# Optimization experiments

Hardware: AMD Instinct MI355X
Metric: run time of the kernel (lower is better)

## Reference

```python
"""One layer of a hybrid bidirectional encoder trunk with parallel head groups (Hymba-style).

The layer is applied with the SAME parameters to two request groups:
  x_prompt (BATCH, SEQ, D_MODEL)        -> y_prompt (BATCH, SEQ, D_MODEL)
  x_sample (DEC_BATCH, DEC_SEQ, D_MODEL) -> y_sample (DEC_BATCH, DEC_SEQ, D_MODEL)

Layer (sandwich RMSNorm around each sub-layer):
  h = RMSNorm_pre(x); p = h @ w_in  (one combined projection, columns partitioned among head groups)
  group A: bidirectional gated DeltaNet (centred short depthwise conv + SiLU on q/k/v, L2-normalised q/k,
           per-head decay, chunked delta rule, one scan per direction with separate decay/beta, summed,
           gated per-head RMSNorm with silu(z))
  group B: bidirectional grouped-query attention with per-head RMS-normalised q/k and 2-D axial rotary
           positions (row = t // GRID_W, col = t % GRID_W), swept in 128-query blocks
  x = x + RMSNorm_post(concat(o_A, o_B) @ w_out)
  x = x + RMSNorm_post2(relu(RMSNorm_pre2(x) @ w_up)^2 @ w_down)
"""
import math
import jax, jax.numpy as jnp
from jax import lax

D_MODEL = 1024
BATCH = 8
SEQ = 8192
DEPTH = 1
DEC_BATCH = 8
DEC_SEQ = 2048

GRID_W = 64
GDN_HEADS = 4
GDN_DK = 128
GDN_DV = 128
CONV_K = 5
CHUNK = 64
ATT_HEADS = 4
ATT_KV_HEADS = 2
ATT_HD = 128
ATT_GROUP = ATT_HEADS // ATT_KV_HEADS
Q_BLOCK = 128
ROPE_THETA = 10000.0
D_FF = 4 * D_MODEL
EPS = 1e-6

GDN_QK = GDN_HEADS * GDN_DK
GDN_VW = GDN_HEADS * GDN_DV
GDN_CONV_W = 2 * GDN_QK + GDN_VW
ATT_Q = ATT_HEADS * ATT_HD
ATT_KV = ATT_KV_HEADS * ATT_HD
MIX_WIDTH = GDN_VW + ATT_Q
IN_SIZES = (GDN_CONV_W, GDN_VW, GDN_HEADS, GDN_HEADS, GDN_HEADS, GDN_HEADS, ATT_Q, ATT_KV, ATT_KV)
IN_WIDTH = sum(IN_SIZES)


def _rmsnorm(x, w):
    xf = x.astype(jnp.float32)
    y = xf * lax.rsqrt(jnp.mean(xf * xf, axis=-1, keepdims=True) + EPS)
    return (y * w.astype(jnp.float32)).astype(x.dtype)


def _l2norm(x):
    return x * lax.rsqrt(jnp.sum(x * x, axis=-1, keepdims=True) + EPS)


def _split_cols(p):
    outs, off = [], 0
    for s in IN_SIZES:
        outs.append(p[..., off:off + s])
        off += s
    return outs


def _gated_delta_chunked(q, k, v, g, beta):
    """Chunked gated delta rule (one direction, float32).
    q,k: (B,T,H,DK) L2-normalised (q pre-scaled); v: (B,T,H,DV); g: (B,T,H) log-decay <= 0; beta: (B,T,H).
    Recurrence: S_t = exp(g_t) (I - beta_t k_t k_t^T) S_{t-1} + beta_t k_t v_t^T,  o_t = S_t^T q_t.
    Returns (B,T,H,DV)."""
    B_, T, H, DK = q.shape
    DV = v.shape[-1]
    N = T // CHUNK

    def to_chunks(a):
        a = a.reshape((B_, N, CHUNK, H) + a.shape[3:])
        return jnp.moveaxis(a, 3, 1)

    qc, kc, vc = to_chunks(q), to_chunks(k), to_chunks(v)
    gc = jnp.cumsum(to_chunks(g), axis=-1)
    bc = to_chunks(beta)

    idx = jnp.arange(CHUNK)
    lower_incl = idx[:, None] >= idx[None, :]
    strict = idx[:, None] > idx[None, :]
    diff = gc[..., :, None] - gc[..., None, :]
    decay = jnp.where(lower_incl, jnp.exp(jnp.where(lower_incl, diff, 0.0)), 0.0)

    k_beta = kc * bc[..., None]
    v_beta = vc * bc[..., None]
    kk = jnp.einsum('bhnid,bhnjd->bhnij', k_beta, kc) * decay
    tri = jnp.eye(CHUNK, dtype=q.dtype) + jnp.where(strict, kk, 0.0)
    rhs = jnp.concatenate([v_beta, k_beta * jnp.exp(gc)[..., None]], axis=-1)
    sol = lax.linalg.triangular_solve(tri, rhs, left_side=True, lower=True, unit_diagonal=True)
    u = sol[..., :DV]
    w = sol[..., DV:]

    qk = jnp.einsum('bhnid,bhnjd->bhnij', qc, kc) * decay
    g_last = gc[..., -1]
    k_to_end = kc * jnp.exp(g_last[..., None] - gc)[..., None]
    q_dec = qc * jnp.exp(gc)[..., None]

    xs = tuple(jnp.moveaxis(a, 2, 0) for a in (q_dec, qk, u, w, k_to_end, g_last))

    def step(S, inp):
        q_d, a_qk, u_c, w_c, k_e, gl = inp
        v_new = u_c - jnp.einsum('bhcd,bhdv->bhcv', w_c, S)
        o = jnp.einsum('bhcd,bhdv->bhcv', q_d, S) + jnp.einsum('bhij,bhjv->bhiv', a_qk, v_new)
        S = S * jnp.exp(gl)[..., None, None] + jnp.einsum('bhcd,bhcv->bhdv', k_e, v_new)
        return S, o

    S0 = jnp.zeros((B_, H, DK, DV), q.dtype)
    _, o = lax.scan(step, S0, xs)
    o = jnp.moveaxis(o, 0, 2).reshape(B_, H, T, DV)
    return jnp.moveaxis(o, 1, 2)


def _gated_deltanet(qkv, z, b_f, b_b, a_f, a_b, conv_w, A_log_f, A_log_b, dt_bias_f, dt_bias_b, gdn_norm_w):
    B_, T, _ = qkv.shape
    qkv = lax.conv_general_dilated(qkv, conv_w[:, None, :].astype(qkv.dtype), window_strides=(1,),
                                   padding=[(CONV_K // 2, CONV_K // 2)],
                                   dimension_numbers=('NWC', 'WIO', 'NWC'),
                                   feature_group_count=GDN_CONV_W)
    qkv = jax.nn.silu(qkv).astype(jnp.float32)
    q = qkv[..., :GDN_QK].reshape(B_, T, GDN_HEADS, GDN_DK)
    k = qkv[..., GDN_QK:2 * GDN_QK].reshape(B_, T, GDN_HEADS, GDN_DK)
    v = qkv[..., 2 * GDN_QK:].reshape(B_, T, GDN_HEADS, GDN_DV)
    q = _l2norm(q) * (GDN_DK ** -0.5)
    k = _l2norm(k)

    def gates(b, a, A_log, dt_bias):
        beta = jax.nn.sigmoid(b.astype(jnp.float32))
        g = -jnp.exp(A_log.astype(jnp.float32)) * jax.nn.softplus(a.astype(jnp.float32) + dt_bias.astype(jnp.float32))
        return g, beta

    g_f, beta_f = gates(b_f, a_f, A_log_f, dt_bias_f)
    g_b, beta_b = gates(b_b, a_b, A_log_b, dt_bias_b)
    o_f = _gated_delta_chunked(q, k, v, g_f, beta_f)
    flip = lambda a: jnp.flip(a, axis=1)
    o_b = flip(_gated_delta_chunked(flip(q), flip(k), flip(v), flip(g_b), flip(beta_b)))
    o = o_f + o_b
    o = o * lax.rsqrt(jnp.mean(o * o, axis=-1, keepdims=True) + EPS) * gdn_norm_w.astype(jnp.float32)
    zz = z.astype(jnp.float32).reshape(B_, T, GDN_HEADS, GDN_DV)
    o = o * jax.nn.silu(zz)
    return o.reshape(B_, T, GDN_VW).astype(z.dtype)


def _rope_half(x, ang):
    m = ang.shape[-1]
    c = jnp.cos(ang)[:, None, :]
    s = jnp.sin(ang)[:, None, :]
    x1, x2 = x[..., :m], x[..., m:]
    return jnp.concatenate([x1 * c - x2 * s, x1 * s + x2 * c], axis=-1)


def _axial_rope(x, row_ang, col_ang):
    half = ATT_HD // 2
    xf = x.astype(jnp.float32)
    return jnp.concatenate([_rope_half(xf[..., :half], row_ang), _rope_half(xf[..., half:], col_ang)], axis=-1)


def _axial_gqa(qf, kf, vf, q_norm_w, k_norm_w):
    B_, T, _ = qf.shape
    rows = T // GRID_W
    row = jnp.repeat(jnp.arange(rows, dtype=jnp.float32), GRID_W)
    col = jnp.tile(jnp.arange(GRID_W, dtype=jnp.float32), rows)
    n_freq = ATT_HD // 4
    inv_freq = ROPE_THETA ** (-jnp.arange(n_freq, dtype=jnp.float32) / n_freq)
    row_ang = row[:, None] * inv_freq[None, :]
    col_ang = col[:, None] * inv_freq[None, :]

    q = _rmsnorm(qf.reshape(B_, T, ATT_HEADS, ATT_HD), q_norm_w)
    k = _rmsnorm(kf.reshape(B_, T, ATT_KV_HEADS, ATT_HD), k_norm_w)
    v = vf.reshape(B_, T, ATT_KV_HEADS, ATT_HD)
    q = _axial_rope(q, row_ang, col_ang).astype(vf.dtype)
    k = _axial_rope(k, row_ang, col_ang).astype(vf.dtype)
    scale = ATT_HD ** -0.5

    nb = T // Q_BLOCK
    qb = q.reshape(B_, nb, Q_BLOCK, ATT_KV_HEADS, ATT_GROUP, ATT_HD)
    qb = jnp.moveaxis(qb, 1, 0)

    def block(qi):
        s = jnp.einsum('bqkgd,btkd->bkgqt', qi, k).astype(jnp.float32) * scale
        p = jax.nn.softmax(s, axis=-1)
        return jnp.einsum('bkgqt,btkd->bqkgd', p.astype(v.dtype), v)

    o = lax.map(block, qb)
    return jnp.moveaxis(o, 0, 1).reshape(B_, T, ATT_Q)


def _layer(x, norm_mix_pre, w_in, conv_w, A_log_f, A_log_b, dt_bias_f, dt_bias_b, gdn_norm_w,
           q_norm_w, k_norm_w, w_out, norm_mix_post, norm_mlp_pre, w_up, w_down, norm_mlp_post):
    h = _rmsnorm(x, norm_mix_pre)
    p = h @ w_in
    qkv_a, z_a, b_f, b_b, a_f, a_b, q_b, k_b, v_b = _split_cols(p)
    o_a = _gated_deltanet(qkv_a, z_a, b_f, b_b, a_f, a_b, conv_w, A_log_f, A_log_b,
                          dt_bias_f, dt_bias_b, gdn_norm_w)
    o_b = _axial_gqa(q_b, k_b, v_b, q_norm_w, k_norm_w)
    mix = jnp.concatenate([o_a, o_b], axis=-1) @ w_out
    x = x + _rmsnorm(mix, norm_mix_post)
    hm = _rmsnorm(x, norm_mlp_pre)
    f = jnp.square(jax.nn.relu(hm @ w_up)) @ w_down
    return x + _rmsnorm(f, norm_mlp_post)


def setup_inputs(seed: int = 0) -> dict:
    key = jax.random.key(seed)
    ks = jax.random.split(key, 20)
    f32 = jnp.float32

    def gain(k, shape):
        return 1.0 + 0.1 * jax.random.normal(k, shape, f32)

    dt = jnp.exp(jax.random.uniform(ks[6], (DEPTH, 2, GDN_HEADS), f32, math.log(0.001), math.log(0.1)))
    dt_bias = dt + jnp.log(-jnp.expm1(-dt))
    A_log = jnp.log(jax.random.uniform(ks[7], (DEPTH, 2, GDN_HEADS), f32, 1.0, 16.0))
    return {
        "x_prompt": jax.random.normal(ks[0], (BATCH, SEQ, D_MODEL), f32),
        "x_sample": jax.random.normal(ks[1], (DEC_BATCH, DEC_SEQ, D_MODEL), f32),
        "norm_mix_pre": gain(ks[2], (DEPTH, D_MODEL)),
        "w_in": jax.random.normal(ks[3], (DEPTH, D_MODEL, IN_WIDTH), f32) * D_MODEL ** -0.5,
        "conv_w": jax.random.normal(ks[4], (DEPTH, CONV_K, GDN_CONV_W), f32) * CONV_K ** -0.5,
        "A_log_f": A_log[:, 0],
        "A_log_b": A_log[:, 1],
        "dt_bias_f": dt_bias[:, 0],
        "dt_bias_b": dt_bias[:, 1],
        "gdn_norm_w": gain(ks[8], (DEPTH, GDN_DV)),
        "q_norm_w": gain(ks[9], (DEPTH, ATT_HD)),
        "k_norm_w": gain(ks[10], (DEPTH, ATT_HD)),
        "w_out": jax.random.normal(ks[11], (DEPTH, MIX_WIDTH, D_MODEL), f32) * MIX_WIDTH ** -0.5,
        "norm_mix_post": gain(ks[12], (DEPTH, D_MODEL)),
        "norm_mlp_pre": gain(ks[13], (DEPTH, D_MODEL)),
        "w_up": jax.random.normal(ks[14], (DEPTH, D_MODEL, D_FF), f32) * D_MODEL ** -0.5,
        "w_down": jax.random.normal(ks[15], (DEPTH, D_FF, D_MODEL), f32) * D_FF ** -0.5,
        "norm_mlp_post": gain(ks[16], (DEPTH, D_MODEL)),
    }


def reference(x_prompt, x_sample, norm_mix_pre, w_in, conv_w, A_log_f, A_log_b, dt_bias_f, dt_bias_b,
              gdn_norm_w, q_norm_w, k_norm_w, w_out, norm_mix_post, norm_mlp_pre, w_up, w_down,
              norm_mlp_post):
    y_prompt = x_prompt
    y_sample = x_sample
    for l in range(DEPTH):
        args = (norm_mix_pre[l], w_in[l], conv_w[l], A_log_f[l], A_log_b[l], dt_bias_f[l], dt_bias_b[l],
                gdn_norm_w[l], q_norm_w[l], k_norm_w[l], w_out[l], norm_mix_post[l], norm_mlp_pre[l],
                w_up[l], w_down[l], norm_mlp_post[l])
        y_prompt = _layer(y_prompt, *args)
        y_sample = _layer(y_sample, *args)
    return (y_prompt, y_sample)
```

## Files before the change

kernel.hip:

```cpp
#include <hip/hip_runtime.h>
#include <hip/hip_cooperative_groups.h>
#include <cstdio>
#include <cstdint>
#include <cstddef>
namespace cg = cooperative_groups;

#ifndef PROBE_MODE
#define PROBE_MODE 0
#endif
#ifndef ONE_LAUNCH
#define ONE_LAUNCH 1
#endif

#define DI __device__ __forceinline__
typedef unsigned short bf16_t;
typedef __attribute__((ext_vector_type(8))) short bf16x8;
typedef __attribute__((ext_vector_type(4))) short s16x4;
typedef __attribute__((ext_vector_type(4))) float f32x4;
typedef __attribute__((ext_vector_type(16))) float f32x16;
typedef __attribute__((ext_vector_type(4))) unsigned u32x4;
typedef __attribute__((ext_vector_type(2))) unsigned u32x2;

constexpr int DM = 1024, MTOK = 81920, MPROMPT = 65536, TP = 8192, TS = 2048;
constexpr int NIN = 3072;
constexpr int WIN_LD = 3088;
constexpr int DFF = 4096;
constexpr float EPS = 1e-6f;

constexpr size_t OFF_WT_IN = 0, OFF_WT_OUT = 6291456, OFF_WT_UP = 8388608, OFF_WT_DOWN = 16777216, OFF_GATES = 25165824,
                 OFF_CTR = 30408704, OFF_H = 31457280, OFF_P = 199229440, OFF_QKVC = 702545920, OFF_X1B = 870318080, OFF_KVC = 954204160, WS_END = 1038090240;

struct Params {
  const float *xp, *xs, *nmp, *w_in, *conv_w, *Alf, *Alb, *dtf, *dtb, *gnw, *qnw, *knw, *w_out, *nmpost, *nmlp, *w_up, *w_down, *nmlppost;
  float* out;
  bf16_t *wt_in, *wt_out, *wt_up, *wt_down;
  float* gates; float* rs2; float* rs1;
  bf16_t *h, *p, *qkvc, *of, *ob, *mix, *hm, *f, *f2, *x1b, *kvc, *mixed;
  unsigned* ctr;
};

constexpr int LDS_BYTES = 163840;
constexpr size_t PSEG_Z = (size_t)81920 * 1536, PSEG_Q = (size_t)81920 * 2048;

typedef __attribute__((ext_vector_type(2))) float f32x2;
typedef __attribute__((ext_vector_type(2))) __bf16 bf16x2_t;
DI unsigned cvtpk(float lo, float hi) { const f32x2 v = {lo, hi}; const bf16x2_t b = __builtin_convertvector(v, bf16x2_t); return __builtin_bit_cast(unsigned, b); }
DI float bflo(unsigned u) { return __uint_as_float(u << 16); }
DI float bfhi(unsigned u) { return __uint_as_float(u & 0xffff0000u); }
DI float bf2f(bf16_t b) { return __uint_as_float((unsigned)b << 16); }
DI bf16_t f2bf(float x) { return (bf16_t)(cvtpk(x, x) & 0xffffu); }
DI float shx(float v, int m, int lane) { return __int_as_float(__builtin_amdgcn_ds_bpermute((lane ^ m) << 2, __float_as_int(v))); }
DI unsigned shxu(unsigned v, int m, int lane) { return (unsigned)__builtin_amdgcn_ds_bpermute((lane ^ m) << 2, (int)v); }
template <int CTRL> DI float dppf(float v) { return __int_as_float(__builtin_amdgcn_update_dpp(0, __float_as_int(v), CTRL, 0xf, 0xf, true)); }
template <int CTRL, int ROWMASK, bool BOUND> DI float dppm(float v) { return __int_as_float(__builtin_amdgcn_update_dpp(0, __float_as_int(v), CTRL, ROWMASK, 0xf, BOUND)); }
DI float wave_scan_incl(float v) {
  v += dppm<0x111, 0xf, true>(v); v += dppm<0x112, 0xf, true>(v); v += dppm<0x114, 0xf, true>(v); v += dppm<0x118, 0xf, true>(v);
  v += dppm<0x142, 0xa, false>(v); v += dppm<0x143, 0xc, false>(v);
  return v;
}
DI float xsum_step(float v, int o) {
  switch (o) {
    case 1: return v + dppf<0xB1>(v);
    case 2: return v + dppf<0x4E>(v);
    case 4: return v + dppf<0x141>(v);
    case 8: return v + dppf<0x140>(v);
    case 16: { auto r = __builtin_amdgcn_permlane16_swap(__float_as_uint(v), __float_as_uint(v), false, false); return __uint_as_float(r[0]) + __uint_as_float(r[1]); }
    default: { auto r = __builtin_amdgcn_permlane32_swap(__float_as_uint(v), __float_as_uint(v), false, false); return __uint_as_float(r[0]) + __uint_as_float(r[1]); }
  }
}
DI float wave_sum(float v, int lane) {
  (void)lane;
#pragma unroll
  for (int o = 1; o <= 32; o <<= 1) v = xsum_step(v, o);
  return v;
}
DI float silu(float x) { return x / (1.f + __expf(-x)); }

constexpr int GBM = 256, GBN = 128, GBK = 64, G_A_BYTES = GBM * GBK * 2, G_B_BYTES = GBN * GBK * 2, G_STAGE = G_A_BYTES + G_B_BYTES;
DI int gswz(int row, int chunk) { return row * 128 + ((chunk ^ ((row >> 1) & 7)) << 4); }

template <class Epi>
DI void gemm_tile(const bf16_t* __restrict__ A, int lda, const bf16_t* __restrict__ Bt, int ldb, int K, int m0, int n0, char* lds, const Epi& epi, int tid_in) {
  const int tid = tid_in, wid = tid >> 6, lane = tid & 63, wm = wid >> 1, wn = wid & 1, fr = lane & 15, fq = lane >> 4;
  f32x4 acc[4][4];
#pragma unroll
  for (int a = 0; a < 4; ++a)
#pragma unroll
    for (int b = 0; b < 4; ++b) acc[a][b] = (f32x4){0.f, 0.f, 0.f, 0.f};
  const bf16_t* Ag = A + (size_t)m0 * lda;
  const bf16_t* Bg = Bt + (size_t)n0 * ldb;
  const int srow = tid >> 3, sc = tid & 7;
  u32x4 ra[4], rb[2];
#define G_LOAD(k0) do { _Pragma("unroll") for (int i = 0; i < 4; ++i) ra[i] = *(const u32x4*)(Ag + (size_t)(srow + 64 * i) * lda + (k0) + sc * 8); \
                        _Pragma("unroll") for (int i = 0; i < 2; ++i) rb[i] = *(const u32x4*)(Bg + (size_t)(srow + 64 * i) * ldb + (k0) + sc * 8); } while (0)
#define G_STORE(st) do { _Pragma("unroll") for (int i = 0; i < 4; ++i) *(u32x4*)((st) + gswz(srow + 64 * i, sc)) = ra[i]; \
                         _Pragma("unroll") for (int i = 0; i < 2; ++i) *(u32x4*)((st) + G_A_BYTES + gswz(srow + 64 * i, sc)) = rb[i]; } while (0)
  G_LOAD(0); G_STORE(lds); __syncthreads();
  const int nk = K / GBK;
  for (int kt = 0; kt < nk; ++kt) {
    char* cur = lds + (kt & 1) * G_STAGE;
    char* nxt = lds + ((kt + 1) & 1) * G_STAGE;
    if (kt + 1 < nk) G_LOAD((kt + 1) * GBK);
#pragma unroll
    for (int ks = 0; ks < 2; ++ks) {
      bf16x8 af[4], bfr[4];
#pragma unroll
      for (int mi = 0; mi < 4; ++mi) af[mi] = *(const bf16x8*)(cur + gswz(wm * 64 + mi * 16 + fr, ks * 4 + fq));
#pragma unroll
      for (int ni = 0; ni < 4; ++ni) bfr[ni] = *(const bf16x8*)(cur + G_A_BYTES + gswz(wn * 64 + ni * 16 + fr, ks * 4 + fq));
#pragma unroll
      for (int mi = 0; mi < 4; ++mi)
#pragma unroll
        for (int ni = 0; ni < 4; ++ni) acc[mi][ni] = __builtin_amdgcn_mfma_f32_16x16x32_bf16(bfr[ni], af[mi], acc[mi][ni], 0, 0, 0);
    }
    if (kt + 1 < nk) G_STORE(nxt);
    __syncthreads();
  }
#undef G_LOAD
#undef G_STORE
#pragma unroll
  for (int mi = 0; mi < 4; ++mi)
#pragma unroll
    for (int ni = 0; ni < 4; ++ni) epi(m0 + wm * 64 + mi * 16 + fr, n0 + wn * 64 + ni * 16 + fq * 4, acc[mi][ni]);
}

struct EpiBf16 {
  bf16_t* O; int ldo;
  DI void operator()(int m, int n, f32x4 v) const { u32x2 w; w.x = cvtpk(v[0], v[1]); w.y = cvtpk(v[2], v[3]); *(u32x2*)(O + (size_t)m * ldo + n) = w; }
};
struct EpiRelu2 {
  bf16_t* O; int ldo;
  DI void operator()(int m, int n, f32x4 v) const {
    float a = fmaxf(v[0], 0.f), b = fmaxf(v[1], 0.f), c = fmaxf(v[2], 0.f), d = fmaxf(v[3], 0.f);
    u32x2 w; w.x = cvtpk(a * a, b * b); w.y = cvtpk(c * c, d * d); *(u32x2*)(O + (size_t)m * ldo + n) = w; }
};

template <class Epi>
DI void gemm_phase(const bf16_t* A, int lda, const bf16_t* Bt, int K, int N, char* lds, const Epi& epi, int tid_in) {
  const int ntn = N / GBN, ntiles = (MTOK / GBM) * ntn;
  for (int t = blockIdx.x; t < ntiles; t += gridDim.x) {
    const int mt = t / ntn, nt = t % ntn;
    gemm_tile(A, lda, Bt, K, K, mt * GBM, nt * GBN, lds, epi, tid_in);
// ... 189 lines not shown
  f32x4 v[16];
#pragma unroll
  for (int i = 0; i < 16; ++i) { v[i] = *(const f32x4*)(W + (size_t)(k0 + r + 4 * i) * ldw + ncol0 + c4); if (ksc != nullptr) v[i] = v[i] * ksc[k0 + r + 4 * i]; }
#pragma unroll
  for (int i = 0; i < 16; ++i) *(f32x4*)(tile + (r + 4 * i) * 68 + c4) = v[i];
#pragma unroll
  for (int kc = 0; kc < 8; ++kc) {
    float x[8];
#pragma unroll
    for (int j = 0; j < 8; ++j) x[j] = tile[(kc * 8 + j) * 68 + lane];
    u32x4 w; w.x = cvtpk(x[0], x[1]); w.y = cvtpk(x[2], x[3]); w.z = cvtpk(x[4], x[5]); w.w = cvtpk(x[6], x[7]);
    *(u32x4*)(Wt + (size_t)(n0 + lane) * K + k0 + kc * 8) = w;
  }
}

DI void phase0(const Params& P, char* lds, int tid_in) {
  const int tid = tid_in, wid = tid >> 6, lane = tid & 63;
  float* tile = (float*)lds + wid * (64 * 68);
  if (blockIdx.x == 0 && tid == 0) *P.ctr = 0u;
  for (int t = blockIdx.x * 8 + wid; t < 3072; t += gridDim.x * 8) {
    if (t < 768) { const int kt = t / 48, nt = t % 48, n0 = nt * 64; transpose_tile(P.w_in, WIN_LD, n0 < 2048 ? n0 : n0 + 16, P.wt_in, 1024, kt * 64, n0, tile, lane, P.nmp); }
    else if (t < 1024) { const int u = t - 768, kt = u / 16, nt = u % 16; transpose_tile(P.w_out, 1024, nt * 64, P.wt_out, 1024, kt * 64, nt * 64, tile, lane); }
    else if (t < 2048) { const int u = t - 1024, kt = u / 64, nt = u % 64; transpose_tile(P.w_up, 4096, nt * 64, P.wt_up, 1024, kt * 64, nt * 64, tile, lane, P.nmlp); }
    else { const int u = t - 2048, kt = u / 16, nt = u % 16; transpose_tile(P.w_down, 1024, nt * 64, P.wt_down, 4096, kt * 64, nt * 64, tile, lane); }
  }
  __syncthreads();
  float* Wg = (float*)lds;
  for (int i = tid; i < 1024 * 16; i += 512) { const int k = i >> 4, c = i & 15; Wg[c * 1024 + k] = P.w_in[(size_t)k * WIN_LD + 2048 + c] * P.nmp[k]; }
  __syncthreads();
  f32x4 nw[4];
#pragma unroll
  for (int j = 0; j < 4; ++j) nw[j] = *(const f32x4*)(P.nmp + j * 256 + lane * 4);
  const int nwaves = gridDim.x * 8;
#pragma unroll 1
  for (int m = (blockIdx.x * 8 + wid) * 2; m < MTOK; m += nwaves * 2) {
    const float* xr = m < MPROMPT ? P.xp + (size_t)m * DM : P.xs + (size_t)(m - MPROMPT) * DM;
    f32x4 x0[4], x1[4]; float ss0 = 0.f, ss1 = 0.f;
#pragma unroll
    for (int j = 0; j < 4; ++j) { x0[j] = __builtin_nontemporal_load((const f32x4*)(xr + j * 256 + lane * 4)); x1[j] = __builtin_nontemporal_load((const f32x4*)(xr + DM + j * 256 + lane * 4)); }
#pragma unroll
    for (int j = 0; j < 4; ++j) { ss0 += x0[j][0] * x0[j][0] + x0[j][1] * x0[j][1] + x0[j][2] * x0[j][2] + x0[j][3] * x0[j][3];
                                  ss1 += x1[j][0] * x1[j][0] + x1[j][1] * x1[j][1] + x1[j][2] * x1[j][2] + x1[j][3] * x1[j][3]; }
    float g0[16], g1[16];
#pragma unroll
    for (int c = 0; c < 16; ++c) { g0[c] = 0.f; g1[c] = 0.f; }
#pragma unroll
    for (int c = 0; c < 16; ++c) {
#pragma unroll
      for (int j = 0; j < 4; ++j) {
        const f32x4 w = *(const f32x4*)(Wg + c * 1024 + j * 256 + lane * 4);
        g0[c] += x0[j][0] * w[0] + x0[j][1] * w[1] + x0[j][2] * w[2] + x0[j][3] * w[3];
        g1[c] += x1[j][0] * w[0] + x1[j][1] * w[1] + x1[j][2] * w[2] + x1[j][3] * w[3];
      }
      if ((c & 3) == 3) asm volatile("" ::: "memory");
    }
    ss0 = wave_sum(ss0, lane); ss1 = wave_sum(ss1, lane);
    const float rs0 = rsqrtf(ss0 * (1.f / DM) + EPS), rs1 = rsqrtf(ss1 * (1.f / DM) + EPS);
    asm volatile("" ::: "memory");
#pragma unroll
    for (int j = 0; j < 4; ++j) {
      const f32x4 h0 = x0[j], h1 = x1[j];
      u32x2 a, b2; a.x = cvtpk(h0[0], h0[1]); a.y = cvtpk(h0[2], h0[3]); b2.x = cvtpk(h1[0], h1[1]); b2.y = cvtpk(h1[2], h1[3]);
      *(u32x2*)(P.h + (size_t)m * DM + j * 256 + lane * 4) = a; *(u32x2*)(P.h + (size_t)(m + 1) * DM + j * 256 + lane * 4) = b2;
    }
#define HALVE(G, N, MASK) do { const bool up_ = (lane & (MASK)) != 0; _Pragma("unroll") for (int k_ = 0; k_ < (N); ++k_) { \
      const float send_ = up_ ? G[k_] : G[k_ + (N)], keep_ = up_ ? G[k_ + (N)] : G[k_]; G[k_] = keep_ + shx(send_, (MASK), lane); } } while (0)
    HALVE(g0, 8, 32); HALVE(g1, 8, 32); HALVE(g0, 4, 16); HALVE(g1, 4, 16); HALVE(g0, 2, 8); HALVE(g1, 2, 8); HALVE(g0, 1, 4); HALVE(g1, 1, 4);
#undef HALVE
    float v0 = g0[0], v1 = g1[0];
    v0 += shx(v0, 2, lane); v1 += shx(v1, 2, lane); v0 += shx(v0, 1, lane); v1 += shx(v1, 1, lane);
    const int cc = ((lane >> 5) & 1) * 8 + ((lane >> 4) & 1) * 4 + ((lane >> 3) & 1) * 2 + ((lane >> 2) & 1);
    if ((lane & 3) < 2) {
      const int rsel = lane & 3;
      const float v = rsel == 0 ? v0 * rs0 : v1 * rs1;
      float r;
      if (cc < 8) r = 1.f / (1.f + __expf(-v));
      else {
        const int dir = (cc - 8) >> 2, hh = cc & 3;
        const float Al = dir ? P.Alb[hh] : P.Alf[hh], db = dir ? P.dtb[hh] : P.dtf[hh];
        const float z = v + db;
        const float sp = z > 20.f ? z : log1pf(expf(z));
        r = -expf(Al) * sp;
      }
      P.gates[(size_t)cc * MTOK + (m + rsel)] = r;
      if (lane < 2) P.rs1[m + rsel] = rsel == 0 ? rs0 : rs1;
    }
  }
}

DI void phase2(const Params& P, int tid_in) {
  const int tid = tid_in, wid = tid >> 6, lane = tid & 63;
  const int nwaves = gridDim.x * 8;
  constexpr int TB = 16;
  for (int item = blockIdx.x * 8 + wid; item < 1280 * 12; item += nwaves) {
    const int ci = item / 12, it = item % 12;
    const int hv = it + 6;
    const long m0 = (long)ci * 64;
    long sb, se;
    if (m0 < MPROMPT) { sb = (m0 / TP) * TP; se = sb + TP; } else { sb = MPROMPT + ((m0 - MPROMPT) / TS) * TS; se = sb + TS; }
    if (it < 6) {
      const int ghv = 2 * it + (lane >> 5), c4 = (lane & 31) * 4, col = ghv * 128 + c4;
      float w[5][4];
#pragma unroll
      for (int j = 0; j < 5; ++j) { const f32x4 wv = *(const f32x4*)(P.conv_w + j * 1536 + col); w[j][0] = wv[0]; w[j][1] = wv[1]; w[j][2] = wv[2]; w[j][3] = wv[3]; }
      u32x2 buf[TB + 4];
#pragma unroll
      for (int j = 0; j < 4; ++j) { const long r = m0 - 2 + j; buf[j] = (r >= sb && r < se) ? *(const u32x2*)(P.p + (size_t)r * 1536 + col) : (u32x2){0u, 0u}; }
      bf16_t* const obase = P.qkvc + ((size_t)(ghv & 3) * MTOK) * 384 + (ghv >> 2) * 128 + c4;
      for (int t0 = 0; t0 < 64; t0 += TB) {
#pragma unroll
        for (int j = 0; j < TB; ++j) { const long r = m0 + t0 + 2 + j; buf[4 + j] = (r >= sb && r < se) ? *(const u32x2*)(P.p + (size_t)r * 1536 + col) : (u32x2){0u, 0u}; }
        float av[TB][4];
#pragma unroll
        for (int t = 0; t < TB; ++t) {
          float x0 = 0.f, x1 = 0.f, x2 = 0.f, x3 = 0.f;
#pragma unroll
          for (int j = 0; j < 5; ++j) { x0 += bflo(buf[t + j].x) * w[j][0]; x1 += bfhi(buf[t + j].x) * w[j][1]; x2 += bflo(buf[t + j].y) * w[j][2]; x3 += bfhi(buf[t + j].y) * w[j][3]; }
          av[t][0] = silu(x0); av[t][1] = silu(x1); av[t][2] = silu(x2); av[t][3] = silu(x3);
        }
        if (it < 4) {
          float ss[TB];
#pragma unroll
          for (int t = 0; t < TB; ++t) ss[t] = (av[t][0] * av[t][0] + av[t][1] * av[t][1]) + (av[t][2] * av[t][2] + av[t][3] * av[t][3]);
#pragma unroll
          for (int o = 1; o <= 16; o <<= 1)
#pragma unroll
            for (int t = 0; t < TB; ++t) ss[t] = xsum_step(ss[t], o);
          const float hs = it < 2 ? 0.08838834764831845f : 1.f;
#pragma unroll
          for (int t = 0; t < TB; ++t) { const float sc = rsqrtf(ss[t] + EPS) * hs; av[t][0] *= sc; av[t][1] *= sc; av[t][2] *= sc; av[t][3] *= sc; }
        }
#pragma unroll
        for (int t = 0; t < TB; ++t) { u32x2 wv; wv.x = cvtpk(av[t][0], av[t][1]); wv.y = cvtpk(av[t][2], av[t][3]); *(u32x2*)(obase + (size_t)(m0 + t0 + t) * 384) = wv; }
#pragma unroll
        for (int j = 0; j < 4; ++j) buf[j] = buf[TB + j];
      }
    } else {
      const int ah = hv - 12;
      constexpr int TB = 32;
      bf16_t* const rbase = ah < 4 ? P.p + PSEG_Q + ah * 128 + lane * 2 : P.kvc + (size_t)(ah - 4) * MTOK * 128 + lane * 2;
      const size_t rstride = ah < 4 ? (size_t)512 : (size_t)128;
      const float* nwp = ah < 4 ? P.qnw : P.knw;
      const float nw0 = nwp[lane * 2], nw1 = nwp[lane * 2 + 1];
      const int i0 = (lane * 2) & 31;
      const float if0 = exp2f(-(float)i0 * (13.287712379549449f / 32.f)), if1 = exp2f(-(float)(i0 + 1) * (13.287712379549449f / 32.f));
      const float rowpos = (float)((m0 - sb) >> 6);
      const bool isx2 = (lane & 16) != 0, iscol = lane >= 32;
      for (int t0 = 0; t0 < 64; t0 += TB) {
        unsigned u[TB]; float a0[TB], a1[TB], ss[TB];
#pragma unroll
        for (int t = 0; t < TB; ++t) u[t] = *(const unsigned*)(rbase + (size_t)(m0 + t0 + t) * rstride);
#pragma unroll
        for (int t = 0; t < TB; ++t) { a0[t] = bflo(u[t]); a1[t] = bfhi(u[t]); ss[t] = a0[t] * a0[t] + a1[t] * a1[t]; }
#pragma unroll
        for (int o = 1; o <= 32; o <<= 1)
#pragma unroll
          for (int t = 0; t < TB; ++t) ss[t] = xsum_step(ss[t], o);
#pragma unroll
        for (int t = 0; t < TB; ++t) {
          const float rs = rsqrtf(ss[t] * (1.f / 128.f) + EPS);
          const float x0 = a0[t] * rs * nw0, x1 = a1[t] * rs * nw1;
          const float pos = iscol ? (float)(t0 + t) : rowpos;
          const float an0 = pos * if0, an1 = pos * if1;
          const float c0 = __cosf(an0), s0 = __sinf(an0), c1 = __cosf(an1), s1 = __sinf(an1);
          const float p0 = shx(x0, 16, lane), p1 = shx(x1, 16, lane);
          const float o0 = isx2 ? (p0 * s0 + x0 * c0) : (x0 * c0 - p0 * s0);
          const float o1 = isx2 ? (p1 * s1 + x1 * c1) : (x1 * c1 - p1 * s1);
          *(unsigned*)(rbase + (size_t)(m0 + t0 + t) * rstride) = cvtpk(o0, o1);
        }
      }
    }
  }
}

constexpr int AD = 128, ANW = 8, AQBLK = 32, AKVBLK = 64, LDQ = 512, LDK = 128, LDO = DM;
constexpr float ASCALE = 0.088388347648318440f, ATHR = 8.f;
constexpr size_t SHM_V = AKVBLK * AD * 2, SHM_K = AKVBLK * AD * 2;
#define KSWZ(row, colB) ((row) * 256 + ((colB) ^ (((row) & 7) << 4)))
#define SBAR() __builtin_amdgcn_sched_barrier(0)
DI int crow(int r, int hi) { return (r & 3) + 8 * (r >> 2) + 4 * hi; }
DI void partialSM(f32x16& p0, f32x16& p1, float& m_reg, float& mn, float& alpha) {
  constexpr float C = ASCALE * 1.4426950408889634f;
  float pmax = p0[0];
#pragma unroll
  for (int r = 1; r < 16; ++r) pmax = fmaxf(pmax, p0[r]);
#pragma unroll
  for (int r = 0; r < 16; ++r) pmax = fmaxf(pmax, p1[r]);
  { auto rr = __builtin_amdgcn_permlane32_swap(__float_as_uint(pmax), __float_as_uint(pmax), false, false);
    pmax = fmaxf(__uint_as_float(rr[0]), __uint_as_float(rr[1])); }
  if (__builtin_expect(__all(pmax - m_reg <= ATHR / ASCALE), 1)) { mn = m_reg; alpha = 1.f; }
  else { mn = fmaxf(m_reg, pmax); alpha = __builtin_amdgcn_exp2f((m_reg - mn) * C); m_reg = mn; }
  const float mnC = -mn * C;
#pragma unroll
  for (int r = 0; r < 16; ++r) p0[r] = fmaf(p0[r], C, mnC);
#pragma unroll
  for (int r = 0; r < 16; ++r) p1[r] = fmaf(p1[r], C, mnC);
#pragma unroll
  for (int r = 0; r < 16; ++r) p0[r] = __builtin_amdgcn_exp2f(p0[r]);
}
DI void finishSM(f32x16& p0, f32x16& p1, float alpha, float& l_reg, bf16x8& pa0, bf16x8& pa1, bf16x8& pa2, bf16x8& pa3) {
#pragma unroll
  for (int r = 0; r < 16; ++r) p1[r] = __builtin_amdgcn_exp2f(p1[r]);
  float ps = 0;
#pragma unroll
  for (int r = 0; r < 16; ++r) ps += p0[r];
#pragma unroll
  for (int r = 0; r < 16; ++r) ps += p1[r];
  { auto rr = __builtin_amdgcn_permlane32_swap(__float_as_uint(ps), __float_as_uint(ps), false, false);
    ps = __uint_as_float(rr[0]) + __uint_as_float(rr[1]); }
  l_reg = l_reg * alpha + ps;
#define PK4(Pv, BASE, OUT) do { unsigned a0 = cvtpk(Pv[BASE + 0], Pv[BASE + 1]), a1 = cvtpk(Pv[BASE + 2], Pv[BASE + 3]);   \
    unsigned b0 = cvtpk(Pv[BASE + 4], Pv[BASE + 5]), b1 = cvtpk(Pv[BASE + 6], Pv[BASE + 7]);                              \
    auto r0 = __builtin_amdgcn_permlane32_swap(a0, b0, false, false); auto r1 = __builtin_amdgcn_permlane32_swap(a1, b1, false, false); \
    u32x4 w = {r0[0], r1[0], r0[1], r1[1]}; OUT = *reinterpret_cast<bf16x8*>(&w); } while (0)
  PK4(p0, 0, pa0); PK4(p0, 8, pa1); PK4(p1, 0, pa2); PK4(p1, 8, pa3);
#undef PK4
}
DI void qkt(f32x16& p0, f32x16& p1, const char* Ks, const bf16x8* qr, int r32, int hi) {
#pragma unroll
  for (int r = 0; r < 16; ++r) { p0[r] = 0.f; p1[r] = 0.f; }
#pragma unroll
  for (int d0 = 0; d0 < 8; ++d0) { const int cb = (d0 * 16 + hi * 8) * 2;
    const bf16x8 b0 = *reinterpret_cast<const bf16x8*>(Ks + KSWZ(r32, cb));
    const bf16x8 b1 = *reinterpret_cast<const bf16x8*>(Ks + KSWZ(32 + r32, cb));
    p0 = __builtin_amdgcn_mfma_f32_32x32x16_bf16(b0, qr[d0], p0, 0, 0, 0);
    p1 = __builtin_amdgcn_mfma_f32_32x32x16_bf16(b1, qr[d0], p1, 0, 0, 0); }
}
DI int v_st(int k, int c) { const int kk = (k & ~0xC) | ((k & 4) << 1) | ((k & 8) >> 1); return ((kk >> 3) * 4 + (c >> 5)) * 512 + ((kk & 7) * 32 + (c & 31)) * 2; }
DI int v_rd_base(int lane) { return ((lane & 3) << 3) | (((lane >> 2) & 3) << 6) | (((lane >> 4) & 1) << 5) | (((lane >> 5) & 1) << 8); }
constexpr int v_rd_off(int d0, int ks, int half) { return d0 * 512 + ks * 4096 + half * 2048; }
template <int OFF> DI s16x4 tr_read(int vb) {
  s16x4 r; asm volatile("ds_read_b64_tr_b16 %0, %1 offset:%2" : "=&v"(r) : "v"(vb), "i"(OFF) : "memory"); return r;
}
template <int D0> DI void pv_one(f32x16& od, int vb, bf16x8 pa0, bf16x8 pa1, bf16x8 pa2, bf16x8 pa3) {
  const s16x4 l0 = tr_read<v_rd_off(D0, 0, 0)>(vb), h0 = tr_read<v_rd_off(D0, 0, 1)>(vb), l1 = tr_read<v_rd_off(D0, 1, 0)>(vb), h1 = tr_read<v_rd_off(D0, 1, 1)>(vb);
  const s16x4 l2 = tr_read<v_rd_off(D0, 2, 0)>(vb), h2 = tr_read<v_rd_off(D0, 2, 1)>(vb), l3 = tr_read<v_rd_off(D0, 3, 0)>(vb), h3 = tr_read<v_rd_off(D0, 3, 1)>(vb);
  asm volatile("s_waitcnt lgkmcnt(0)" ::: "memory"); SBAR();
#define PKV(L, H) (bf16x8){L[0], L[1], L[2], L[3], H[0], H[1], H[2], H[3]}
  od = __builtin_amdgcn_mfma_f32_32x32x16_bf16(pa0, PKV(l0, h0), od, 0, 0, 0);
  od = __builtin_amdgcn_mfma_f32_32x32x16_bf16(pa1, PKV(l1, h1), od, 0, 0, 0);
  od = __builtin_amdgcn_mfma_f32_32x32x16_bf16(pa2, PKV(l2, h2), od, 0, 0, 0);
  od = __builtin_amdgcn_mfma_f32_32x32x16_bf16(pa3, PKV(l3, h3), od, 0, 0, 0);
#undef PKV
}
DI void pv_d0(f32x16* o, int vb, bf16x8 pa0, bf16x8 pa1, bf16x8 pa2, bf16x8 pa3) {
  pv_one<0>(o[0], vb, pa0, pa1, pa2, pa3); pv_one<1>(o[1], vb, pa0, pa1, pa2, pa3); pv_one<2>(o[2], vb, pa0, pa1, pa2, pa3); pv_one<3>(o[3], vb, pa0, pa1, pa2, pa3);
}

DI void attn_unit(const bf16_t* __restrict__ Qb, const bf16_t* __restrict__ Kh, const bf16_t* __restrict__ Vh, bf16_t* __restrict__ Ob, int seq, char* lds, int tid_in) {
  const int tid = tid_in, wid = tid >> 6, lane = tid & 63, r32 = lane & 31, hi = lane >> 5;
  char* V_lds = lds; char* K_lds = lds + 2 * SHM_V;
// ... 29 lines not shown
  qkt(pA0, pA1, K_lds, qr, r32, hi); partialSM(pA0, pA1, m_reg, mnA, alA);
  SLOAD1(AKVBLK); if (2 < NT) SLOAD0(2 * AKVBLK);
  SWAIT(); SWRITE1(1); __syncthreads();
  if (__builtin_amdgcn_readfirstlane(wid) >= 4) __builtin_amdgcn_s_setprio(1);
  for (int j = 1; j + 1 < NT; j += 2) {
    SBAR(); qkt(pB0, pB1, K_lds + SHM_K, qr, r32, hi);
    finishSM(pA0, pA1, alA, l_reg, pa0, pa1, pa2, pa3); SBAR();
    SLOAD1((j + 2) * AKVBLK); SBAR();
    pv_d0(o, vb0, pa0, pa1, pa2, pa3); partialSM(pB0, pB1, m_reg, mnB, alB);
    __syncthreads(); SWAIT(); SWRITE0(0);
    RESC(alB); __syncthreads();
    SBAR(); qkt(pA0, pA1, K_lds, qr, r32, hi);
    finishSM(pB0, pB1, alB, l_reg, pa0, pa1, pa2, pa3); SBAR();
    if (j + 3 < NT) SLOAD0((j + 3) * AKVBLK); SBAR();
    pv_d0(o, vb0 + (int)SHM_V, pa0, pa1, pa2, pa3); partialSM(pA0, pA1, m_reg, mnA, alA);
    __syncthreads(); SWAIT(); SWRITE1(1);
    RESC(alA); __syncthreads();
  }
  SBAR(); qkt(pB0, pB1, K_lds + SHM_K, qr, r32, hi);
  finishSM(pA0, pA1, alA, l_reg, pa0, pa1, pa2, pa3); SBAR();
  pv_d0(o, vb0, pa0, pa1, pa2, pa3); partialSM(pB0, pB1, m_reg, mnB, alB);
  __syncthreads(); RESC(alB);
  finishSM(pB0, pB1, alB, l_reg, pa0, pa1, pa2, pa3); SBAR();
  pv_d0(o, vb0 + (int)SHM_V, pa0, pa1, pa2, pa3);
  if (hi == 0) li_l[r32] = l_reg; asm volatile("s_waitcnt lgkmcnt(0)" ::: "memory");
  float rli[16];
#pragma unroll
  for (int r = 0; r < 16; ++r) rli[r] = __builtin_amdgcn_rcpf(li_l[crow(r, hi)]);
  bf16_t* Ow = Ob + (long)(wid * AQBLK) * LDO;
#pragma unroll
  for (int r = 0; r < 16; ++r) { const int orow = crow(r, hi);
#pragma unroll
    for (int d0 = 0; d0 < 4; ++d0) Ow[(long)orow * LDO + d0 * 32 + r32] = f2bf(o[d0][r] * rli[r]); }
  __builtin_amdgcn_s_setprio(0);
#undef SLOAD0
#undef SLOAD1
#undef SWRITE0
#undef SWRITE1
#undef SWAIT
#undef RESC
  __syncthreads();
}

constexpr int RB64 = 144, RB128 = 272;
constexpr int L_KS = 0  , L_QS = 18432, L_KT = L_QS + 17408, L_VT = L_KT + 18432, L_TP = L_VT + 18432  ,
              L_QK = L_TP + 9216, L_AF = L_QK + 9216  , L_ST = L_AF + 17408, L_VS = L_ST + 34816  ,
              L_SM = L_VS + 18432, L_END = L_SM + 1344;
static_assert(L_END <= 163840, "LDS budget");
DI int swz128(int row, int chunk) { return row * RB64 + (chunk << 4); }
DI int swz256(int row, int chunk) { return row * RB128 + (chunk << 4); }
template <int RBA, int RBB, int KSTEPS> DI void mma_nt(f32x16& acc, const char* A, int arow, const char* Bt, int brow, int kh) {
#pragma unroll
  for (int s = 0; s < KSTEPS; ++s) {
    const int ch = 2 * s + kh;
    const bf16x8 a = *(const bf16x8*)(A + (RBA == 128 ? swz128(arow, ch) : swz256(arow, ch)));
    const bf16x8 b = *(const bf16x8*)(Bt + (RBB == 128 ? swz128(brow, ch) : swz256(brow, ch)));
    acc = __builtin_amdgcn_mfma_f32_32x32x16_bf16(a, b, acc, 0, 0, 0);
  }
}
DI bf16_t wordhalf(unsigned w, int h) { return (bf16_t)(h ? (w >> 16) : (w & 0xffffu)); }

DI void gdn_chain(const Params& P, int chain, char* lds, int tid_in) {
  const int tid = tid_in, wid = tid >> 6, lane = tid & 63, r32 = lane & 31, hi = lane >> 5;
  const int dir = chain & 1, head = (chain >> 1) & 3, seq = chain >> 3;
  const long base = seq < 8 ? (long)seq * TP : (long)MPROMPT + (long)(seq - 8) * TS;
  const int T = seq < 8 ? TP : TS, NC = T / 64;
  char* Ks = lds + L_KS; char* Qs = lds + L_QS; char* KT = lds + L_KT; char* VT = lds + L_VT; char* Tp = lds + L_TP; char* Tpp = lds + L_KS;
  char* QKm = lds + L_QK; char* NW = lds + L_AF; char* ST = lds + L_ST; char* VNT = lds + L_KS; char* VST = lds + L_VS;
  float* Af = (float*)(lds + L_AF); float* Tf = (float*)(lds + L_VS); float* Xs = (float*)(lds + L_TP);
  constexpr int AFS = 68;
  float* gcs = (float*)(lds + L_SM); float* betas = gcs + 64; float* egcs = gcs + 128; float* ees = gcs + 192; float* misc = gcs + 256;
  bf16_t* ob = dir ? P.ob : P.of;
  __syncthreads();
  for (int i = tid; i < 34816 / 16; i += 512) *(u32x4*)(ST + i * 16) = (u32x4){0u, 0u, 0u, 0u};
  f32x16 S0, S1;
#pragma unroll
  for (int r = 0; r < 16; ++r) { S0[r] = 0.f; S1[r] = 0.f; }
  const int lrow = lane, lch = wid * 2;
  u32x4 pq0, pq1, pk0, pk1, pv0, pv1; float pg = 0.f, pb = 0.f;
#define TOKOF(n, row) (base + (dir ? (long)(T - 1 - ((n) * 64 + (row))) : (long)((n) * 64 + (row))))
#define GLOADC(n) do { const long tk_ = TOKOF(n, lrow); const bf16_t* rp_ = P.qkvc + ((size_t)head * MTOK + (size_t)tk_) * 384 + lch * 8; \
    pq0 = *(const u32x4*)(rp_); pq1 = *(const u32x4*)(rp_ + 8); pk0 = *(const u32x4*)(rp_ + 128); pk1 = *(const u32x4*)(rp_ + 136); \
    pv0 = *(const u32x4*)(rp_ + 256); pv1 = *(const u32x4*)(rp_ + 264); \
    if (wid == 0) { pb = P.gates[(size_t)(dir * 4 + head) * MTOK + tk_]; pg = P.gates[(size_t)(8 + dir * 4 + head) * MTOK + tk_]; } } while (0)
  GLOADC(0);
  __syncthreads();
  for (int n = 0; n < NC; ++n) {
    int tidv = tid_in; asm volatile("" : "+v"(tidv));
    const int tid = tidv, lane = tid & 63, r32 = lane & 31, hi = lane >> 5, lrow = lane;
    *(u32x4*)(Ks + swz256(lrow, lch)) = pk0; *(u32x4*)(Ks + swz256(lrow, lch + 1)) = pk1;
    *(u32x4*)(Qs + swz256(lrow, lch)) = pq0; *(u32x4*)(Qs + swz256(lrow, lch + 1)) = pq1;
    {
      const bool odd = (lane & 1) != 0; const int rb = (lrow & ~1) * 2;
#pragma unroll
      for (int w = 0; w < 4; ++w) {
        const int d = lch * 8 + 2 * w + (odd ? 1 : 0);
        { const unsigned self = pk0[w], oth = shxu(self, 1, lane); *(unsigned*)(KT + d * RB64 + rb) = odd ? ((oth >> 16) | (self & 0xffff0000u)) : ((self & 0xffffu) | (oth << 16)); }
        { const unsigned self = pk1[w], oth = shxu(self, 1, lane); *(unsigned*)(KT + (d + 8) * RB64 + rb) = odd ? ((oth >> 16) | (self & 0xffff0000u)) : ((self & 0xffffu) | (oth << 16)); }
        { const unsigned self = pv0[w], oth = shxu(self, 1, lane); *(unsigned*)(VT + d * RB64 + rb) = odd ? ((oth >> 16) | (self & 0xffff0000u)) : ((self & 0xffffu) | (oth << 16)); }
        { const unsigned self = pv1[w], oth = shxu(self, 1, lane); *(unsigned*)(VT + (d + 8) * RB64 + rb) = odd ? ((oth >> 16) | (self & 0xffff0000u)) : ((self & 0xffffu) | (oth << 16)); }
      }
    }
    if (wid == 0) {
      const float c = wave_scan_incl(pg);
      const float gl = __int_as_float(__builtin_amdgcn_readlane(__float_as_int(c), 63));
      gcs[lane] = c; betas[lane] = pb; egcs[lane] = __expf(c); ees[lane] = __expf(gl - c); if (lane == 0) misc[0] = __expf(gl);
    }
    __syncthreads();
    {
      const int which = wid >> 2, mi = (wid >> 1) & 1, ni = wid & 1;
      f32x16 acc;
#pragma unroll
      for (int r = 0; r < 16; ++r) acc[r] = 0.f;
      if (which == 0) {
        if (mi >= ni) mma_nt<256, 256, 8>(acc, Ks, mi * 32 + r32, Ks, ni * 32 + r32, hi);
        const int j = ni * 32 + r32; const float gj = gcs[j];
#pragma unroll
        for (int r = 0; r < 16; ++r) {
          const int i = mi * 32 + crow(r, hi); const float dec = __expf(fminf(gcs[i] - gj, 0.f));
          Af[i * AFS + j] = (i > j) ? betas[i] * acc[r] * dec : 0.f;
        }
      } else {
        if (mi >= ni) mma_nt<256, 256, 8>(acc, Ks, ni * 32 + r32, Qs, mi * 32 + r32, hi);
        const int i = mi * 32 + r32; const float gi = gcs[i];
#pragma unroll
        for (int g = 0; g < 4; ++g) {
          const int j0 = ni * 32 + 8 * g + 4 * hi; float v[4];
#pragma unroll
          for (int e = 0; e < 4; ++e) { const int j = j0 + e; v[e] = (i >= j) ? acc[4 * g + e] * __expf(fminf(gi - gcs[j], 0.f)) : 0.f; }
          u32x2 w; w.x = cvtpk(v[0], v[1]); w.y = cvtpk(v[2], v[3]);
          *(u32x2*)(QKm + i * RB64 + j0 * 2) = w;
        }
      }
    }
    __syncthreads();
    if (wid == 0) {
      const int b = lane >> 4, c = lane & 15;
      const float* Ab = Af + (16 * b) * AFS + 16 * b;
      float t[16];
#pragma unroll
      for (int i = 0; i < 16; ++i) {
        float sacc = 0.f;
        asm volatile("" ::: "memory");
#pragma unroll
        for (int j4 = 0; j4 * 4 < i; ++j4) {
          const f32x4 a = *(const f32x4*)(Ab + i * AFS + j4 * 4);
#pragma unroll
          for (int e = 0; e < 4; ++e) if (j4 * 4 + e < i) sacc += a[e] * t[j4 * 4 + e];
        }
        t[i] = (i == c) ? 1.f : -sacc;
      }
#pragma unroll
      for (int i = 0; i < 16; ++i) Tf[(16 * b + i) * AFS + 16 * b + c] = t[i];
    } else {
      for (int e = tid - 64; e < 1536; e += 448) {
        const int blk = e >> 8, ii = (e >> 4) & 15, jj = e & 15;
        const int bi = blk < 3 ? 0 : (blk < 5 ? 1 : 2), bj = blk < 3 ? blk + 1 : (blk < 5 ? blk - 1 : 3);
        Tf[(16 * bi + ii) * AFS + 16 * bj + jj] = 0.f;
      }
    }
    __syncthreads();
#pragma unroll
    for (int d = 1; d <= 3; ++d) {
      const int nb = 4 - d;
      const int blk = tid >> 6, ii = (tid >> 2) & 15, j4 = (tid & 3) * 4, bi = blk + d, bj = blk;
      if (tid < nb * 64) {
        f32x4 sacc = (f32x4){0.f, 0.f, 0.f, 0.f};
        for (int bk = bj; bk < bi; ++bk)
#pragma unroll
          for (int k4 = 0; k4 < 4; ++k4) {
            const f32x4 a = *(const f32x4*)(Af + (16 * bi + ii) * AFS + 16 * bk + k4 * 4);
#pragma unroll
            for (int kk = 0; kk < 4; ++kk) sacc += a[kk] * *(const f32x4*)(Tf + (16 * bk + k4 * 4 + kk) * AFS + 16 * bj + j4);
          }
        *(f32x4*)(Xs + blk * 256 + ii * 16 + j4) = sacc;
      }
      __syncthreads();
      if (tid < nb * 64) {
        f32x4 sacc = (f32x4){0.f, 0.f, 0.f, 0.f};
#pragma unroll
        for (int k4 = 0; k4 < 4; ++k4) {
          const f32x4 a = *(const f32x4*)(Tf + (16 * bi + ii) * AFS + 16 * bi + k4 * 4);
#pragma unroll
          for (int kk = 0; kk < 4; ++kk) sacc += a[kk] * *(const f32x4*)(Xs + blk * 256 + (k4 * 4 + kk) * 16 + j4);
        }
        *(f32x4*)(Tf + (16 * bi + ii) * AFS + 16 * bj + j4) = -sacc;
      }
// ... 415 lines not shown
```

Before: 4.290 ms.

## Transpose gate storage, pack q/k norm-rope into half-wave items, use bpermute scan

Gate values are now stored token-major (16 per token) rather than gate-major, so the DeltaNet chunk loader reads beta and decay for one token from nearby addresses. The q/k RMSNorm plus rotary work in phase2 now has each lane handle four elements and each wave process two heads, cutting the work items from twelve to nine per chunk and swapping a cross-lane shuffle for a DPP row op. The DPP-based inclusive scan is replaced by a log-step ds_bpermute scan, which may be slower but avoids DPP row-broadcast behaviour that can differ across hardware. Gate reads per lane become strided by 16 floats in exchange.

```diff
diff --git a/kernel.hip b/kernel.hip
--- a/kernel.hip
+++ b/kernel.hip
@@ -52,12 +52,6 @@
 DI float shx(float v, int m, int lane) { return __int_as_float(__builtin_amdgcn_ds_bpermute((lane ^ m) << 2, __float_as_int(v))); }
 DI unsigned shxu(unsigned v, int m, int lane) { return (unsigned)__builtin_amdgcn_ds_bpermute((lane ^ m) << 2, (int)v); }
 template <int CTRL> DI float dppf(float v) { return __int_as_float(__builtin_amdgcn_update_dpp(0, __float_as_int(v), CTRL, 0xf, 0xf, true)); }
-template <int CTRL, int ROWMASK, bool BOUND> DI float dppm(float v) { return __int_as_float(__builtin_amdgcn_update_dpp(0, __float_as_int(v), CTRL, ROWMASK, 0xf, BOUND)); }
-DI float wave_scan_incl(float v) {
-  v += dppm<0x111, 0xf, true>(v); v += dppm<0x112, 0xf, true>(v); v += dppm<0x114, 0xf, true>(v); v += dppm<0x118, 0xf, true>(v);
-  v += dppm<0x142, 0xa, false>(v); v += dppm<0x143, 0xc, false>(v);
-  return v;
-}
 DI float xsum_step(float v, int o) {
   switch (o) {
     case 1: return v + dppf<0xB1>(v);
@@ -413,7 +407,7 @@
         const float sp = z > 20.f ? z : log1pf(expf(z));
         r = -expf(Al) * sp;
       }
-      P.gates[(size_t)cc * MTOK + (m + rsel)] = r;
+      P.gates[(size_t)(m + rsel) * 16 + cc] = r;
       if (lane < 2) P.rs1[m + rsel] = rsel == 0 ? rs0 : rs1;
     }
   }
@@ -423,9 +417,8 @@
   const int tid = tid_in, wid = tid >> 6, lane = tid & 63;
   const int nwaves = gridDim.x * 8;
   constexpr int TB = 16;
-  for (int item = blockIdx.x * 8 + wid; item < 1280 * 12; item += nwaves) {
-    const int ci = item / 12, it = item % 12;
-    const int hv = it + 6;
+  for (int item = blockIdx.x * 8 + wid; item < 1280 * 9; item += nwaves) {
+    const int ci = item / 9, it = item % 9;
     const long m0 = (long)ci * 64;
     long sb, se;
     if (m0 < MPROMPT) { sb = (m0 / TP) * TP; se = sb + TP; } else { sb = MPROMPT + ((m0 - MPROMPT) / TS) * TS; se = sb + TS; }
@@ -467,37 +460,41 @@
         for (int j = 0; j < 4; ++j) buf[j] = buf[TB + j];
       }
     } else {
-      const int ah = hv - 12;
-      constexpr int TB = 32;
-      bf16_t* const rbase = ah < 4 ? P.p + PSEG_Q + ah * 128 + lane * 2 : P.kvc + (size_t)(ah - 4) * MTOK * 128 + lane * 2;
+      const int l32 = lane & 31, c4 = l32 * 4, ah = 2 * (it - 6) + (lane >> 5);
+      constexpr int TBA = 16;
+      bf16_t* const rbase = ah < 4 ? P.p + PSEG_Q + ah * 128 + c4 : P.kvc + (size_t)(ah - 4) * MTOK * 128 + c4;
       const size_t rstride = ah < 4 ? (size_t)512 : (size_t)128;
-      const float* nwp = ah < 4 ? P.qnw : P.knw;
-      const float nw0 = nwp[lane * 2], nw1 = nwp[lane * 2 + 1];
-      const int i0 = (lane * 2) & 31;
-      const float if0 = exp2f(-(float)i0 * (13.287712379549449f / 32.f)), if1 = exp2f(-(float)(i0 + 1) * (13.287712379549449f / 32.f));
+      const f32x4 nw = *(const f32x4*)((ah < 4 ? P.qnw : P.knw) + c4);
+      float ifr[4];
+#pragma unroll
+      for (int e = 0; e < 4; ++e) ifr[e] = exp2f(-(float)(4 * (l32 & 7) + e) * (13.287712379549449f / 32.f));
       const float rowpos = (float)((m0 - sb) >> 6);
-      const bool isx2 = (lane & 16) != 0, iscol = lane >= 32;
-      for (int t0 = 0; t0 < 64; t0 += TB) {
-        unsigned u[TB]; float a0[TB], a1[TB], ss[TB];
-#pragma unroll
-        for (int t = 0; t < TB; ++t) u[t] = *(const unsigned*)(rbase + (size_t)(m0 + t0 + t) * rstride);
-#pragma unroll
-        for (int t = 0; t < TB; ++t) { a0[t] = bflo(u[t]); a1[t] = bfhi(u[t]); ss[t] = a0[t] * a0[t] + a1[t] * a1[t]; }
-#pragma unroll
-        for (int o = 1; o <= 32; o <<= 1)
-#pragma unroll
-          for (int t = 0; t < TB; ++t) ss[t] = xsum_step(ss[t], o);
-#pragma unroll
-        for (int t = 0; t < TB; ++t) {
+      const bool isx2 = (l32 & 8) != 0, iscol = l32 >= 16;
+      for (int t0 = 0; t0 < 64; t0 += TBA) {
+        u32x2 u[TBA]; float xv[TBA][4], ss[TBA];
+#pragma unroll
+        for (int t = 0; t < TBA; ++t) u[t] = *(const u32x2*)(rbase + (size_t)(m0 + t0 + t) * rstride);
+#pragma unroll
+        for (int t = 0; t < TBA; ++t) { xv[t][0] = bflo(u[t].x); xv[t][1] = bfhi(u[t].x); xv[t][2] = bflo(u[t].y); xv[t][3] = bfhi(u[t].y);
+          ss[t] = (xv[t][0] * xv[t][0] + xv[t][1] * xv[t][1]) + (xv[t][2] * xv[t][2] + xv[t][3] * xv[t][3]); }
+#pragma unroll
+        for (int o = 1; o <= 16; o <<= 1)
+#pragma unroll
+          for (int t = 0; t < TBA; ++t) ss[t] = xsum_step(ss[t], o);
+#pragma unroll
+        for (int t = 0; t < TBA; ++t) {
           const float rs = rsqrtf(ss[t] * (1.f / 128.f) + EPS);
-          const float x0 = a0[t] * rs * nw0, x1 = a1[t] * rs * nw1;
           const float pos = iscol ? (float)(t0 + t) : rowpos;
-          const float an0 = pos * if0, an1 = pos * if1;
-          const float c0 = __cosf(an0), s0 = __sinf(an0), c1 = __cosf(an1), s1 = __sinf(an1);
-          const float p0 = shx(x0, 16, lane), p1 = shx(x1, 16, lane);
-          const float o0 = isx2 ? (p0 * s0 + x0 * c0) : (x0 * c0 - p0 * s0);
-          const float o1 = isx2 ? (p1 * s1 + x1 * c1) : (x1 * c1 - p1 * s1);
-          *(unsigned*)(rbase + (size_t)(m0 + t0 + t) * rstride) = cvtpk(o0, o1);
+          float ov[4];
+#pragma unroll
+          for (int e = 0; e < 4; ++e) {
+            const float x = xv[t][e] * rs * nw[e];
+            const float an = pos * ifr[e], cs = __cosf(an), sn = __sinf(an);
+            const float pr = dppf<0x128>(x);
+            ov[e] = isx2 ? (pr * sn + x * cs) : (x * cs - pr * sn);
+          }
+          u32x2 w; w.x = cvtpk(ov[0], ov[1]); w.y = cvtpk(ov[2], ov[3]);
+          *(u32x2*)(rbase + (size_t)(m0 + t0 + t) * rstride) = w;
         }
       }
     }
@@ -693,7 +690,7 @@
 #define GLOADC(n) do { const long tk_ = TOKOF(n, lrow); const bf16_t* rp_ = P.qkvc + ((size_t)head * MTOK + (size_t)tk_) * 384 + lch * 8; \
     pq0 = *(const u32x4*)(rp_); pq1 = *(const u32x4*)(rp_ + 8); pk0 = *(const u32x4*)(rp_ + 128); pk1 = *(const u32x4*)(rp_ + 136); \
     pv0 = *(const u32x4*)(rp_ + 256); pv1 = *(const u32x4*)(rp_ + 264); \
-    if (wid == 0) { pb = P.gates[(size_t)(dir * 4 + head) * MTOK + tk_]; pg = P.gates[(size_t)(8 + dir * 4 + head) * MTOK + tk_]; } } while (0)
+    if (wid == 0) { const float* gp_ = P.gates + (size_t)tk_ * 16 + dir * 4 + head; pb = gp_[0]; pg = gp_[8]; } } while (0)
   GLOADC(0);
   __syncthreads();
   for (int n = 0; n < NC; ++n) {
@@ -713,7 +710,9 @@
       }
     }
     if (wid == 0) {
-      const float c = wave_scan_incl(pg);
+      float c = pg;
+#pragma unroll
+      for (int o = 1; o < 64; o <<= 1) { const float t = __int_as_float(__builtin_amdgcn_ds_bpermute((lane >= o ? lane - o : lane) << 2, __float_as_int(c))); if (lane >= o) c += t; }
       const float gl = __int_as_float(__builtin_amdgcn_readlane(__float_as_int(c), 63));
       gcs[lane] = c; betas[lane] = pb; egcs[lane] = __expf(c); ees[lane] = __expf(gl - c); if (lane == 0) misc[0] = __expf(gl);
     }
```

New measurement: 4.229 ms (median of 2 runs). No clear change (-1.4%).
